# Optimization experiments

Hardware: AMD Instinct MI355X
Metric: run time of the kernel (lower is better)

Reference implementation:

```python
import math
import jax, jax.numpy as jnp
from jax import lax

D_MODEL = 2048
BATCH = 4
SEQ = 4096
DEPTH = 2

HEAD_DIM = 64
WA_HEADS = 12
WA_KV_HEADS = 4
WA_WIDTH = WA_HEADS * HEAD_DIM
WA_KV_WIDTH = WA_KV_HEADS * HEAD_DIM
WINDOW = 128
WA_BLOCK = 128
T5_BUCKETS = 32
T5_MAX_DIST = 128
ML_HEADS = 4
ML_HEAD_DIM = 128
ML_WIDTH = ML_HEADS * ML_HEAD_DIM
ML_CHUNK = 64
NA_HEADS = 12
NA_WIDTH = NA_HEADS * HEAD_DIM
GRID_W = 64
NA_KH_MAX = 8
NA_KW = 16

MIX_WIDTH = WA_WIDTH + ML_WIDTH + NA_WIDTH
IN_SIZES = (
    WA_WIDTH, WA_KV_WIDTH, WA_KV_WIDTH, WA_WIDTH,
    ML_WIDTH, ML_WIDTH, ML_WIDTH, ML_WIDTH, ML_WIDTH, 4 * ML_HEADS,
    NA_WIDTH, NA_WIDTH, NA_WIDTH, NA_WIDTH,
)
IN_WIDTH = sum(IN_SIZES)
DEEPNORM_ALPHA = (2 * DEPTH) ** 0.25
DEEPNORM_BETA = (8 * DEPTH) ** -0.25
LN_EPS = 1e-5


def layer_norm(x, g, b):
    xf = x.astype(jnp.float32)
    mu = jnp.mean(xf, axis=-1, keepdims=True)
    var = jnp.mean(jnp.square(xf - mu), axis=-1, keepdims=True)
    y = (xf - mu) * lax.rsqrt(var + LN_EPS) * g.astype(jnp.float32) + b.astype(jnp.float32)
    return y.astype(x.dtype)


def split_columns(u):
    pts = []
    acc = 0
    for s in IN_SIZES[:-1]:
        acc += s
        pts.append(acc)
    return jnp.split(u, pts, axis=-1)


def t5_bucket(rel):
    half = T5_BUCKETS // 2
    max_exact = half // 2
    ret = jnp.where(rel > 0, half, 0)
    n = jnp.abs(rel)
    nf = jnp.maximum(n, 1).astype(jnp.float32)
    large = max_exact + (jnp.log(nf / max_exact) / math.log(T5_MAX_DIST / max_exact)
                         * (half - max_exact)).astype(jnp.int32)
    large = jnp.minimum(large, half - 1)
    return ret + jnp.where(n < max_exact, n, large)


def window_gqa(q, k, v, t5_table, sink):
    B, S = q.shape[0], q.shape[1]
    blk = WA_BLOCK
    nb = S // blk
    G = WA_HEADS // WA_KV_HEADS
    qb = q.reshape(B, nb, blk, WA_KV_HEADS, G, HEAD_DIM)
    pad = ((0, 0), (blk, blk), (0, 0), (0, 0))
    kp = jnp.pad(k, pad).reshape(B, nb + 2, blk, WA_KV_HEADS, HEAD_DIM)
    vp = jnp.pad(v, pad).reshape(B, nb + 2, blk, WA_KV_HEADS, HEAD_DIM)
    kb = jnp.concatenate([kp[:, :-2], kp[:, 1:-1], kp[:, 2:]], axis=2)
    vb = jnp.concatenate([vp[:, :-2], vp[:, 1:-1], vp[:, 2:]], axis=2)
    s = jnp.einsum('bnqhgd,bnkhd->bnhgqk', qb, kb,
                   preferred_element_type=jnp.float32) * (HEAD_DIM ** -0.5)
    qi = jnp.arange(blk)
    kj = jnp.arange(3 * blk)
    rel = (kj[None, :] - blk) - qi[:, None]
    bias = t5_table.astype(jnp.float32)[t5_bucket(rel)]
    bias = bias.transpose(2, 0, 1).reshape(WA_KV_HEADS, G, blk, 3 * blk)
    key_pos = (jnp.arange(nb)[:, None] - 1) * blk + kj[None, :]
    in_seq = (key_pos >= 0) & (key_pos < S)
    valid = (jnp.abs(rel) <= WINDOW)[None] & in_seq[:, None, :]
    s = jnp.where(valid[None, :, None, None], s + bias[None, None], -jnp.inf)
    sk = sink.astype(jnp.float32).reshape(1, 1, WA_KV_HEADS, G, 1, 1)
    m = jnp.maximum(jnp.max(s, axis=-1, keepdims=True), sk)
    p = jnp.exp(s - m)
    den = jnp.sum(p, axis=-1, keepdims=True) + jnp.exp(sk - m)
    o = jnp.einsum('bnhgqk,bnkhd->bnqhgd', p / den, vb.astype(jnp.float32))
    return o.reshape(B, S, WA_HEADS * HEAD_DIM)


def mlstm_direction(q, k, v, i_pre, f_pre):
    B, H, S, d = q.shape
    L = ML_CHUNK
    nc = S // L
    q = q.reshape(B, H, nc, L, d) * (d ** -0.5)
    k = k.reshape(B, H, nc, L, d)
    v = v.reshape(B, H, nc, L, d)
    ig = i_pre.reshape(B, H, nc, L)
    b = jnp.cumsum(jax.nn.log_sigmoid(f_pre).reshape(B, H, nc, L), axis=-1)
    g = b[..., -1]
    a = g[..., None] - b + ig
    m_loc = jnp.max(a, axis=-1)
    w = jnp.exp(a - m_loc[..., None])
    C_loc = jnp.einsum('bhcs,bhcsd,bhcse->bhcde', w, v, k)
    n_loc = jnp.einsum('bhcs,bhcsd->bhcd', w, k)

    def step(carry, xs):
        C, n, m = carry
        g_c, m_l, C_l, n_l = xs
        m_new = jnp.maximum(g_c + m, m_l)
        sp = jnp.exp(g_c + m - m_new)
        sl = jnp.exp(m_l - m_new)
        C_new = sp[..., None, None] * C + sl[..., None, None] * C_l
        n_new = sp[..., None] * n + sl[..., None] * n_l
        return (C_new, n_new, m_new), (C, n, m)

    init = (jnp.zeros((B, H, d, d), jnp.float32), jnp.zeros((B, H, d), jnp.float32),
            jnp.zeros((B, H), jnp.float32))
    xs = (jnp.moveaxis(g, 2, 0), jnp.moveaxis(m_loc, 2, 0),
          jnp.moveaxis(C_loc, 2, 0), jnp.moveaxis(n_loc, 2, 0))
    _, (C_prev, n_prev, m_prev) = lax.scan(step, init, xs)
    C_prev = jnp.moveaxis(C_prev, 0, 2)
    n_prev = jnp.moveaxis(n_prev, 0, 2)
    m_prev = jnp.moveaxis(m_prev, 0, 2)

    D = b[..., :, None] - b[..., None, :] + ig[..., None, :]
    lower = jnp.tril(jnp.ones((L, L), dtype=bool))
    D = jnp.where(lower, D, -jnp.inf)
    m_inter = b + m_prev[..., None]
    m_t = jnp.maximum(m_inter, jnp.max(D, axis=-1))
    qk = jnp.einsum('bhctd,bhcsd->bhcts', q, k) * jnp.exp(D - m_t[..., None])
    inter_w = jnp.exp(m_inter - m_t)
    num = (jnp.einsum('bhcts,bhcsd->bhctd', qk, v)
           + inter_w[..., None] * jnp.einsum('bhcde,bhcte->bhctd', C_prev, q))
    den = jnp.sum(qk, axis=-1) + inter_w * jnp.einsum('bhcd,bhctd->bhct', n_prev, q)
    h = num / jnp.maximum(jnp.abs(den), jnp.exp(-m_t))[..., None]
    return h.reshape(B, H, S, d)


def mlstm_mixer(q, k, v, o_pre, if_pre, f_bias, norm_g):
    B, S = q.shape[0], q.shape[1]

    def heads(t):
        return t.reshape(B, S, ML_HEADS, ML_HEAD_DIM).transpose(0, 2, 1, 3).astype(jnp.float32)

    qh, kh, vh = heads(q), heads(k), heads(v)
    gates = if_pre.astype(jnp.float32).reshape(B, S, 4, ML_HEADS).transpose(2, 0, 3, 1)
    fb = f_bias.astype(jnp.float32)
    i_f, f_f = gates[0], gates[1] + fb[0][:, None]
    i_b, f_b = gates[2], gates[3] + fb[1][:, None]

    def rev(t):
        return jnp.flip(t, axis=2)

    h_f = mlstm_direction(qh, kh, vh, i_f, f_f)
    h_b = rev(mlstm_direction(rev(qh), rev(kh), rev(vh), rev(i_b), rev(f_b)))
    h = (h_f + h_b).transpose(0, 2, 1, 3)
    h = jax.nn.sigmoid(o_pre.astype(jnp.float32)).reshape(B, S, ML_HEADS, ML_HEAD_DIM) * h
    mu = jnp.mean(h, axis=-1, keepdims=True)
    var = jnp.mean(jnp.square(h - mu), axis=-1, keepdims=True)
    h = (h - mu) * lax.rsqrt(var + LN_EPS)
    return h.reshape(B, S, ML_WIDTH) * norm_g.astype(jnp.float32)


def neighbourhood_attn(q, k, v, rpb):
    B, S, H, dh = q.shape
    rows = S // GRID_W
    kh = min(NA_KH_MAX, rows)
    kw = NA_KW
    r = jnp.arange(rows)
    c = jnp.arange(GRID_W)
    row_start = jnp.clip(r - kh // 2, 0, rows - kh)
    key_rows = row_start[:, None] + jnp.arange(kh)[None, :]
    col_start = jnp.clip(c - kw // 2, 0, GRID_W - kw)
    col_ok = (c[None, :] >= col_start[:, None]) & (c[None, :] < col_start[:, None] + kw)
    qg = q.reshape(B, rows, GRID_W, H, dh)
    kg = k.reshape(B, rows, GRID_W, H, dh)[:, key_rows]
    vg = v.reshape(B, rows, GRID_W, H, dh)[:, key_rows]
    s = jnp.einsum('brchd,brkxhd->bhrckx', qg, kg,
                   preferred_element_type=jnp.float32) * (dh ** -0.5)
    dr_idx = (key_rows - r[:, None]) + NA_KH_MAX - 1
    dc_idx = jnp.clip(c[None, :] - c[:, None], -(kw - 1), kw - 1) + kw - 1
    bias = rpb.astype(jnp.float32)[:, dr_idx[:, None, :, None], dc_idx[None, :, None, :]]
    s = jnp.where(col_ok[None, None, None, :, None, :], s + bias[None], -jnp.inf)
    p = jax.nn.softmax(s.reshape(B, H, rows, GRID_W, kh * GRID_W), axis=-1)
    p = p.reshape(B, H, rows, GRID_W, kh, GRID_W)
    o = jnp.einsum('bhrckx,brkxhd->brchd', p, vg.astype(jnp.float32))
    return o.reshape(B, S, H * dh)


def hybrid_layer(x, w_in, b_in, w_out, b_out, ln_g, ln_b, t5_table, sink, f_bias, ml_norm_g, rpb):
    B, S, _ = x.shape
    u = jnp.matmul(x, w_in) + b_in
    (wa_q, wa_k, wa_v, wa_z, ml_q, ml_k, ml_v, ml_o, ml_z, ml_if,
     na_q, na_k, na_v, na_z) = split_columns(u)
    ya = window_gqa(wa_q.reshape(B, S, WA_HEADS, HEAD_DIM),
                    wa_k.reshape(B, S, WA_KV_HEADS, HEAD_DIM),
                    wa_v.reshape(B, S, WA_KV_HEADS, HEAD_DIM), t5_table, sink)
    yb = mlstm_mixer(ml_q, ml_k, ml_v, ml_o, ml_if, f_bias, ml_norm_g)
    yc = neighbourhood_attn(na_q.reshape(B, S, NA_HEADS, HEAD_DIM),
                            na_k.reshape(B, S, NA_HEADS, HEAD_DIM),
                            na_v.reshape(B, S, NA_HEADS, HEAD_DIM), rpb)
    y = jnp.concatenate([ya * jax.nn.silu(wa_z.astype(jnp.float32)),
                         yb * jax.nn.silu(ml_z.astype(jnp.float32)),
                         yc * jax.nn.silu(na_z.astype(jnp.float32))], axis=-1).astype(x.dtype)
    out = jnp.matmul(y, w_out) + b_out
    return layer_norm(DEEPNORM_ALPHA * x + out, ln_g, ln_b)


def setup_inputs(seed: int = 0) -> dict:
    key = jax.random.key(seed)
    ks = jax.random.split(key, 14)
    nrm = jax.random.normal
    f32 = jnp.float32
    x = nrm(ks[0], (BATCH, SEQ, D_MODEL), f32)
    emb_ln_g = 1.0 + 0.02 * nrm(ks[1], (D_MODEL,), f32)
    emb_ln_b = 0.02 * nrm(ks[2], (D_MODEL,), f32)
    w_in = nrm(ks[3], (DEPTH, D_MODEL, IN_WIDTH), f32) * (D_MODEL ** -0.5)
    b_in = 0.02 * nrm(ks[4], (DEPTH, IN_WIDTH), f32)
    w_out = nrm(ks[5], (DEPTH, MIX_WIDTH, D_MODEL), f32) * (MIX_WIDTH ** -0.5) * DEEPNORM_BETA
    b_out = 0.02 * nrm(ks[6], (DEPTH, D_MODEL), f32)
    ln_g = 1.0 + 0.02 * nrm(ks[7], (DEPTH, D_MODEL), f32)
    ln_b = 0.02 * nrm(ks[8], (DEPTH, D_MODEL), f32)
    t5_bias = 0.1 * nrm(ks[9], (T5_BUCKETS, WA_HEADS), f32)
    sink = 0.5 * nrm(ks[10], (DEPTH, WA_HEADS), f32)
    ml_f_bias = (jnp.linspace(3.0, 6.0, ML_HEADS, dtype=f32)[None, None, :]
                 + 0.1 * nrm(ks[11], (DEPTH, 2, ML_HEADS), f32))
    ml_norm_g = 1.0 + 0.02 * nrm(ks[12], (DEPTH, ML_WIDTH), f32)
    na_rpb = 0.1 * nrm(ks[13], (DEPTH, NA_HEADS, 2 * NA_KH_MAX - 1, 2 * NA_KW - 1), f32)
    return {"x": x, "emb_ln_g": emb_ln_g, "emb_ln_b": emb_ln_b, "w_in": w_in, "b_in": b_in,
            "w_out": w_out, "b_out": b_out, "ln_g": ln_g, "ln_b": ln_b, "t5_bias": t5_bias,
            "sink": sink, "ml_f_bias": ml_f_bias, "ml_norm_g": ml_norm_g, "na_rpb": na_rpb}


def reference(x, emb_ln_g, emb_ln_b, w_in, b_in, w_out, b_out, ln_g, ln_b, t5_bias,
              sink, ml_f_bias, ml_norm_g, na_rpb):
    h = layer_norm(x, emb_ln_g, emb_ln_b)
    for l in range(DEPTH):
        h = hybrid_layer(h, w_in[l], b_in[l], w_out[l], b_out[l], ln_g[l], ln_b[l],
                         t5_bias, sink[l], ml_f_bias[l], ml_norm_g[l], na_rpb[l])
    return h
```

## Files before the change

### kernel.hip

```cpp
#include <hip/hip_runtime.h>
#include <cstdio>
#include <cstdint>

#ifndef REP_P0
#define REP_P0 1
#endif
#ifndef REP_G1
#define REP_G1 1
#endif
#ifndef REP_M1
#define REP_M1 1
#endif
#ifndef REP_WA
#define REP_WA 1
#endif
#ifndef REP_NA
#define REP_NA 1
#endif
#ifndef REP_M3
#define REP_M3 1
#endif
#ifndef REP_GATES
#define REP_GATES 1
#endif
// ... 76 lines not shown
    for (int o = 1; o < 64; o <<= 1) { const float t = shi(v, lane - o); if (lane >= o) v += t; }
    return v;
}
__device__ __forceinline__ float scan_sum_down(float v, int lane) {
#pragma unroll
    for (int o = 1; o < 64; o <<= 1) { const float t = shi(v, lane + o); if (lane + o < 64) v += t; }
    return v;
}
__device__ __forceinline__ float scan_max_up(float v, int lane) {
#pragma unroll
    for (int o = 1; o < 64; o <<= 1) { const float t = shi(v, lane - o); if (lane >= o) v = fmaxf(v, t); }
    return v;
}
__device__ __forceinline__ float scan_max_down(float v, int lane) {
#pragma unroll
    for (int o = 1; o < 64; o <<= 1) { const float t = shi(v, lane + o); if (lane + o < 64) v = fmaxf(v, t); }
    return v;
}
__device__ __forceinline__ int t5_bucket(int rel) {
    const int n = rel < 0 ? -rel : rel; const int ret = rel > 0 ? 16 : 0;
    const int large = 8 + (n >= 12) + (n >= 16) + (n >= 23) + (n >= 32) + (n >= 46) + (n >= 64) + (n >= 91);
    return ret + (n < 8 ? n : large);
}
#define PIN16(a) asm volatile("" : "+v"(a[0]), "+v"(a[1]), "+v"(a[2]), "+v"(a[3]), "+v"(a[4]), "+v"(a[5]), "+v"(a[6]), "+v"(a[7]), "+v"(a[8]), "+v"(a[9]), "+v"(a[10]), "+v"(a[11]), "+v"(a[12]), "+v"(a[13]), "+v"(a[14]), "+v"(a[15]))
#define MFMA32(a, b, c) __builtin_amdgcn_mfma_f32_32x32x16_bf16((a), (b), (c), 0, 0, 0)
__device__ __forceinline__ bf16x8 pack8(const f32x16& x, int s) {
    u32x4 p; p.x = cvt_pk_bf16(x[8 * s], x[8 * s + 1]); p.y = cvt_pk_bf16(x[8 * s + 2], x[8 * s + 3]); p.z = cvt_pk_bf16(x[8 * s + 4], x[8 * s + 5]); p.w = cvt_pk_bf16(x[8 * s + 6], x[8 * s + 7]);
    return __builtin_bit_cast(bf16x8, p);
}
__device__ __forceinline__ f32x16 zero16() { f32x16 z;
#pragma unroll
    for (int i = 0; i < 16; ++i) z[i] = 0.f; return z; }

__device__ __forceinline__ size_t fm_off(int tok, int base, int sh, int col) { const int rho = col >> 3; return (size_t)((tok & ~31) + (rho >> sh)) * 6144 + base + (rho & ((1 << sh) - 1)) * 256 + (tok & 31) * 8; }
__device__ __forceinline__ size_t bqk_off(int tok, int col) { return fm_off(tok, 1792, 2, col); }
namespace pg8 {
constexpr int BM = 256, BK = 64, HALF = 128, HTB = HALF * BK * 2, STAGE_BYTES = 8 * HTB, NXCD = 8, WGM = 4;
__device__ __forceinline__ int lds_byte(int r, int c) { const int st = (r >> 4) * 2 + (c >> 5), rr = r & 15, cc = c & 31, ob = rr * 64 + cc * 2; return st * 1024 + (ob ^ (((ob >> 9) & 1) << 5)); }
__device__ __forceinline__ void stage_rc(int b, int& R, int& C) { const int st = b / 1024, sb = b % 1024, swz = sb ^ (((sb >> 9) & 1) << 5); R = (st >> 1) * 16 + swz / 64; C = (st & 1) * 32 + (swz % 64) / 2; }
__device__ __forceinline__ int perm32(int rho) { const int n = rho >> 4, i = rho & 15; return 8 * (i >> 2) + 4 * n + (i & 3); }

struct Unit { const char* a; const char* b; int pm, pn, kind; };

__device__ __forceinline__ bool tile_of(int i, int G, int c, int nM, int nN, int& pm, int& pn) {
    const int nwg = nM * nN; const long L = (long)i * G + c; if (L >= nwg) return false;
    int wgid = (int)L; { const int q = nwg / NXCD, r = nwg % NXCD, xcd = wgid % NXCD, off = wgid / NXCD; wgid = (xcd < r ? xcd * (q + 1) : r * (q + 1) + (xcd - r) * q) + off; }
    const int nig = WGM * nN, gid = wgid / nig, fm = gid * WGM, gsz = (nM - fm) < WGM ? (nM - fm) : WGM;
    pm = fm + ((wgid % nig) % gsz); pn = (wgid % nig) / gsz; return true;
}
constexpr size_t TSTEP = (size_t)256 * 2048 * 2;
struct Sched1 {
    const char* X; const char* W; int G, c;
    __device__ __forceinline__ bool next(int i, Unit& u) const {
        int pm, pn;
        if (G == 256) {
            if (i >= 8) return false;
            const int x = c & 7, k = c >> 3, j = i;
            if (i == 7) { if (c >= 128) return false; pm = 8 * x + (k & 7); pn = 28 + (k >> 3); }
            else if (j < 4) { pm = 16 * j + 4 * (x & 3) + (k & 3); pn = 8 * (x >> 2) + (k >> 2); }
            else if (j < 6) { pm = 32 * (j - 4) + 8 * (x & 3) + (k & 7); pn = 16 + 4 * (x >> 2) + (k >> 3); }
            else { pm = 8 * x + (k & 7); pn = 24 + (k >> 3); }
            if (pn >= 25) pn += 2;
        } else if (!tile_of(i, G, c, 64, 32, pm, pn)) return false;
        u.pm = pm; u.pn = pn;
        if (pn < 24) { u.kind = 0; u.a = X + (size_t)pm * TSTEP; u.b = W + (size_t)pn * TSTEP; }
        else { u.kind = 1; u.a = W + (size_t)pn * TSTEP; u.b = X + (size_t)pm * TSTEP; }
        return true;
    }
};
struct Sched2 {
    const char* Y; const char* W; int G, c;
    __device__ __forceinline__ bool next(int i, Unit& u) const {
        int pm, pn; if (!tile_of(i, G, c, 64, 8, pm, pn)) return false;
        u.pm = pm; u.pn = pn; u.kind = 2; u.a = Y + (size_t)pm * TSTEP; u.b = W + (size_t)pn * TSTEP; return true;
    }
};

struct Epi1 {
    static constexpr bool PERM = true;
    bf16* Unat; bf16* Ut; const float* bias;
    __device__ __forceinline__ void operator()(const f32x4 (&acc)[2][2][4][2], const Unit& u, int wr, int wc, int fr, int fq) const {
        if (u.kind == 0) {
            const bool fmaj = u.pn >= 7 && u.pn <= 14;
            const int fbase = u.pn <= 10 ? N_BQ : (u.pn <= 12 ? N_BO : N_BZ), frpr = u.pn <= 10 ? 2 : 1;
            const int row0 = u.pm * BM + wr * 64 + fr, col0 = u.pn * BM + wc * 32 + 8 * fq;
            f32x4 bv[2][2];
#pragma unroll
            for (int bj = 0; bj < 2; ++bj)
#pragma unroll
                for (int n = 0; n < 2; ++n) bv[bj][n] = *(const f32x4*)(bias + col0 + bj * HALF + 4 * n);
#pragma unroll
            for (int ai = 0; ai < 2; ++ai)
#pragma unroll
                for (int m = 0; m < 4; ++m) { const int row = row0 + ai * HALF + m * 16; bf16* rowp = Unat + (size_t)row * LDN + col0;
#pragma unroll
                    for (int bj = 0; bj < 2; ++bj) { const f32x4 v0 = acc[ai][bj][m][0] + bv[bj][0], v1 = acc[ai][bj][m][1] + bv[bj][1];
                        u32x4 w; w.x = cvt_pk_bf16(v0[0], v0[1]); w.y = cvt_pk_bf16(v0[2], v0[3]); w.z = cvt_pk_bf16(v1[0], v1[1]); w.w = cvt_pk_bf16(v1[2], v1[3]);
                        bf16* dst = fmaj ? Unat + fm_off(row, fbase, frpr, col0 + bj * HALF - fbase) : rowp + bj * HALF;
                        *(u32x4*)dst = w; } }
        } else {
            const int nrow0 = (u.pn - 24) * BM + wr * 64 + fr, tok0 = u.pm * BM + wc * 32 + 8 * fq;
#pragma unroll
            for (int ai = 0; ai < 2; ++ai)
#pragma unroll
                for (int m = 0; m < 4; ++m) { const int nr = nrow0 + ai * HALF + m * 16; const float bs = bias[6144 + nr]; bf16* rowp = Ut + (size_t)nr * M + tok0;
#pragma unroll
                    for (int bj = 0; bj < 2; ++bj) { const f32x4 v0 = acc[ai][bj][m][0] + bs, v1 = acc[ai][bj][m][1] + bs;
                        u32x4 w; w.x = cvt_pk_bf16(v0[0], v0[1]); w.y = cvt_pk_bf16(v0[2], v0[3]); w.z = cvt_pk_bf16(v1[0], v1[1]); w.w = cvt_pk_bf16(v1[2], v1[3]);
                        *(u32x4*)(rowp + bj * HALF) = w; } }
        }
    }
};
template <int L> struct Epi2 {
    static constexpr bool PERM = true;
    float* Tf; bf16* Tb; const float* bias; const float* srcf; const bf16* srcb; const float* stat; const float* gam; const float* bet; bf16* Tb_hi;
    __device__ __forceinline__ void operator()(const f32x4 (&acc)[2][2][4][2], const Unit& u, int wr, int wc, int fr, int fq) const {
        const int row0 = u.pm * BM + wr * 64 + fr, col0 = u.pn * BM + wc * 32 + 8 * fq;
        bf16* const Tbu = (Tb_hi && u.pm >= 32) ? Tb_hi - (size_t)8192 * DM : Tb;
        float mean[2][4], rs[2][4];
#pragma unroll
        for (int ai = 0; ai < 2; ++ai)
#pragma unroll
            for (int m = 0; m < 4; ++m) { mean[ai][m] = 0.f; rs[ai][m] = 0.f; }
#pragma unroll
        for (int bj = 0; bj < 2; ++bj) { const int c = col0 + bj * HALF;
            f32x4 g0 = {0.f, 0.f, 0.f, 0.f}, g1 = g0, b0 = *(const f32x4*)(bias + c), b1 = *(const f32x4*)(bias + c + 4);
#pragma unroll
            for (int ai = 0; ai < 2; ++ai)
#pragma unroll
                for (int m = 0; m < 4; ++m) { const size_t off = (size_t)(row0 + ai * HALF + m * 16) * DM + c;
                    f32x4 t0, t1;
// ... 386 lines not shown
}

constexpr int WA_K = 0, WA_V = 65536, WA_VSTR = 1032, WA_TB = WA_V + 64 * WA_VSTR  , WA_TBS = 320, WA_END = WA_TB + 3 * WA_TBS * 4;
static_assert(WA_END <= MISC_OFF, "WA LDS map");
__device__ __forceinline__ void wattn_item(Ctx& F, int item, int l) {
    const int b = item >> 6, kvh = (item >> 4) & 3, p = item & 15;
    const int tokb = b * SEQ, kpos0 = 256 * p - 128;
    LAS unsigned char* lds = F.lds;
    {
        u32x4 kr[8], vr[8];
        const int kc0 = F.tid >> 3, c = F.tid & 7;
#pragma unroll
        for (int j = 0; j < 8; ++j) { const int kk = kc0 + 64 * j; int pos = kpos0 + kk; pos = pos < 0 ? 0 : (pos > SEQ - 1 ? SEQ - 1 : pos);
            kr[j] = *(const u32x4*)(F.unat + (size_t)(tokb + pos) * LDN + N_AK + kvh * 64 + c * 8); }
        const int d0 = F.tid >> 6, cc = F.tid & 63;
        int vpos = kpos0 + cc * 8; vpos = vpos < 0 ? 0 : (vpos > SEQ - 8 ? SEQ - 8 : vpos);
#pragma unroll
        for (int j = 0; j < 8; ++j) vr[j] = *(const u32x4*)(F.ut + (size_t)(T_AV + kvh * 64 + d0 + 8 * j) * M + tokb + vpos);
#pragma unroll
        for (int j = 0; j < 8; ++j) { const int kk = kc0 + 64 * j; *(LAS u32x4*)(lds + WA_K + kk * 128 + ((c ^ ((kk >> 1) & 7)) << 4)) = kr[j]; }
#pragma unroll
        for (int j = 0; j < 8; ++j) { LAS unsigned char* dst = lds + WA_V + (d0 + 8 * j) * WA_VSTR + cc * 16;
            *(LAS u32x2*)dst = (u32x2){vr[j].x, vr[j].y}; *(LAS u32x2*)(dst + 8) = (u32x2){vr[j].z, vr[j].w}; }
    }
    LAS float* tbw = (LAS float*)(lds + WA_TB);
    for (int i = F.tid; i < 3 * WA_TBS; i += NTHR) { const int g = i / WA_TBS, idx = i % WA_TBS - 31; tbw[i] = (idx >= 0 && idx <= 256) ? F.t5[t5_bucket(idx - 128) * 12 + kvh * 3 + g] * LOG2E : -INFINITY; }
    const int qt = F.wave, r = F.lane & 31, h = F.lane >> 5, ql = 32 * qt + r;
    const int tokq = tokb + 256 * p + ql;
    unsigned bad[16];
#pragma unroll
    for (int i = 0; i < 16; ++i) bad[i] = (unsigned)(WA_TB + (crow(i, h) - r + 31) * 4);
    bf16x8 qf[4];
#pragma unroll
    for (int s = 0; s < 4; ++s) qf[s] = *(const bf16x8*)(F.unat + (size_t)tokq * LDN + N_AQ + (kvh * 3) * 64 + 16 * s + 8 * h);
    __syncthreads();
    const int dlo = (p == 0) ? ((4 - qt) > 0 ? (4 - qt) : 0) : 0;
    const int dhi = (p == 15) ? ((12 - qt) < 9 ? (12 - qt) : 9) : 9;
#pragma unroll 1
    for (int g = 0; g < 3; ++g) {
        const int head = kvh * 3 + g;
        bf16x8 qn[4];
        if (g < 2) {
#pragma unroll
            for (int s = 0; s < 4; ++s) qn[s] = *(const bf16x8*)(F.unat + (size_t)tokq * LDN + N_AQ + (head + 1) * 64 + 16 * s + 8 * h);
        } else {
#pragma unroll
            for (int s = 0; s < 4; ++s) qn[s] = qf[s];
        }
        const bf16* zp = F.unat + (size_t)tokq * LDN + N_AZ + head * 64 + 8 * h;
        u32x2 zz[8];
#pragma unroll
        for (int p = 0; p < 4; ++p) { const u32x4 q_ = *(const u32x4*)(zp + 16 * p); zz[2 * p] = (u32x2){q_.x, q_.y}; zz[2 * p + 1] = (u32x2){q_.z, q_.w}; }
        float m = F.sink[l * 12 + head] * LOG2E, lsum = h ? 0.f : 1.f;
        f32x16 O0 = zero16(), O1 = zero16();
        const unsigned goff = (unsigned)(g * WA_TBS * 4);
#pragma unroll
        for (int dt_ = 0; dt_ < 9; ++dt_) {
            if (dt_ >= dlo && dt_ < dhi) {
                const int kt = qt + dt_;
                f32x16 S = zero16();
                const int krow_ = kt * 32 + r;
#pragma unroll
                for (int s = 0; s < 4; ++s) { const bf16x8 kf = *(const LAS bf16x8*)(lds + WA_K + krow_ * 128 + (((2 * s + h) ^ ((krow_ >> 1) & 7)) << 4)); S = MFMA32(kf, qf[s], S); }
                float bs[16];
#pragma unroll
                for (int i = 0; i < 16; ++i) bs[i] = *(const LAS float*)(lds + (bad[i] + goff) + dt_ * 128);
                float mx = -INFINITY;
#pragma unroll
                for (int i = 0; i < 16; ++i) { const float sv = fmaf(S[i], C2A, bs[i]); S[i] = sv; mx = fmaxf(mx, sv); }
                if (__builtin_amdgcn_ballot_w64(mx > m + 6.f) != 0ull) {
                    mx = fmaxf(mx, shx(mx, 32, F.lane));
                    const float mn = fmaxf(m, mx), al = ex2(m - mn); m = mn; lsum *= al;
#pragma unroll
                    for (int i = 0; i < 16; ++i) { O0[i] *= al; O1[i] *= al; }
                }
#pragma unroll
                for (int i = 0; i < 16; ++i) { const float pv = ex2(S[i] - m); S[i] = pv; lsum += pv; }
                const bf16x8 pb0 = pack8(S, 0), pb1 = pack8(S, 1);
#pragma unroll
                for (int s2 = 0; s2 < 2; ++s2) {
                    const int kof = (kt * 32 + 16 * s2 + 4 * h) * 2;
                    const s16x4 a0 = *(const LAS s16x4*)(lds + WA_V + r * WA_VSTR + kof), a1 = *(const LAS s16x4*)(lds + WA_V + r * WA_VSTR + kof + 16);
                    const s16x4 c0 = *(const LAS s16x4*)(lds + WA_V + (32 + r) * WA_VSTR + kof), c1 = *(const LAS s16x4*)(lds + WA_V + (32 + r) * WA_VSTR + kof + 16);
                    const bf16x8 v0 = __builtin_shufflevector(a0, a1, 0, 1, 2, 3, 4, 5, 6, 7), v1 = __builtin_shufflevector(c0, c1, 0, 1, 2, 3, 4, 5, 6, 7);
                    O0 = MFMA32(v0, s2 ? pb1 : pb0, O0); O1 = MFMA32(v1, s2 ? pb1 : pb0, O1);
// ... 121 lines not shown
    pk0 = pv0 = pk1 = pv1 = (u32x4){0u, 0u, 0u, 0u};
#pragma unroll
    for (int s = 0; s < 4; ++s) qn[s] = (bf16x8){0, 0, 0, 0, 0, 0, 0, 0};
#pragma unroll 1
    for (int item = it0; item < it1; ++item) {
        int b, head, r0, rs0; na_decode(item, b, head, r0, rs0);
        const int bh = b * 12 + head, need_hi = (rs0 + 8) < 63 ? (rs0 + 8) : 63, tokb = b * SEQ;
        if (bh != have_bh) {
            NaRegs R;
#pragma unroll
            for (int jj = 0; jj < 9; ++jj) { const int gr = (rs0 + jj) < 63 ? (rs0 + jj) : 63; na_row_issue(F, b, head, gr, R.k[jj], R.v[jj]); }
#pragma unroll
            for (int jj = 0; jj < 9; ++jj) { if (rs0 + jj <= 63) na_row_commit(F, rs0 + jj, R.k[jj], R.v[jj]); }
            LAS float* tbw = (LAS float*)(lds + NA_TB);
            for (int i = F.tid; i < 465; i += NTHR) tbw[i] = F.rpb[(size_t)(l * 12 + head) * 465 + i] * LOG2E;
            have_bh = bh;
        } else {
            if (pf_n > 0) na_row_commit(F, pf_lo, pk0, pv0);
            if (pf_n > 1) na_row_commit(F, pf_lo + 1, pk1, pv1);
        }
        have_hi = need_hi;
        if (bh != tb_bh) { LDS_BARRIER(); tb_bh = bh; }
        { const LAS float* tb = (const LAS float*)(lds + NA_TB); const int jj = F.tid >> 8, kidx = (F.tid >> 5) & 7, dci = F.tid & 31;
          int rsq = r0 + jj - 4; rsq = rsq < 0 ? 0 : (rsq > 56 ? 56 : rsq); const int dr = rsq + kidx - (r0 + jj) + 7;
          ((LAS float*)(lds + NA_TI))[F.tid] = dci < 31 ? tb[dr * 31 + dci] : -INFINITY; }
        const int qrow = r0 + j; int rsj = qrow - 4; rsj = rsj < 0 ? 0 : (rsj > 56 ? 56 : rsj);
        const int tokq = tokb + qrow * 64 + qc;
        bf16x8 qf[4];
        if (have_qn) {
#pragma unroll
            for (int s = 0; s < 4; ++s) qf[s] = qn[s];
        } else {
#pragma unroll
            for (int s = 0; s < 4; ++s) qf[s] = *(const bf16x8*)(F.unat + (size_t)tokq * LDN + N_CQ + head * 64 + 16 * s + 8 * h);
        }
        const bf16* zp = F.unat + (size_t)tokq * LDN + N_CZ + head * 64 + 32 * khalf + 4 * h;
        u32x2 zz[4];
#pragma unroll
        for (int g4 = 0; g4 < 4; ++g4) zz[g4] = *(const u32x2*)(zp + 8 * g4);
        LDS_BARRIER();
        pf_n = 0; have_qn = false;
        if (item + 1 < it1) {
            int nb, nhead, nr0, nrs0; na_decode(item + 1, nb, nhead, nr0, nrs0);
            if (nb * 12 + nhead == bh) {
                const int nhi = (nrs0 + 8) < 63 ? (nrs0 + 8) : 63;
                pf_lo = have_hi + 1; pf_n = nhi - have_hi;
                if (pf_n > 0) na_row_issue(F, b, head, pf_lo, pk0, pv0);
                if (pf_n > 1) na_row_issue(F, b, head, pf_lo + 1, pk1, pv1);
            }
            const int ntokq = nb * SEQ + (nr0 + j) * 64 + qc;
#pragma unroll
            for (int s = 0; s < 4; ++s) qn[s] = *(const bf16x8*)(F.unat + (size_t)ntokq * LDN + N_CQ + nhead * 64 + 16 * s + 8 * h);
            have_qn = true;
        }
        float m = -1e30f, lsum = 0.f;
        f32x16 O0 = zero16(), O1 = zero16();
        if (ch == 0) na_tiles<0>(lds, qf, badf, badc, rsj, khalf, r, h, m, lsum, O0, O1); else na_tiles<1>(lds, qf, badf, badc, rsj, khalf, r, h, m, lsum, O0, O1);
        lsum += shx(lsum, 32, F.lane);
        LAS unsigned* xq = (LAS unsigned*)(lds + NA_X + qt * NA_XQ);
        LAS float* xf = (LAS float*)(lds + NA_X + qt * NA_XQ + 2048);
        bf16* yp = F.yb + (size_t)tokq * DM + 1280 + head * 64 + 32 * khalf + 4 * h;
        if (khalf == 1) {
#pragma unroll
            for (int i = 0; i < 8; ++i) xq[i * 64 + F.lane] = cvt_pk_bf16(O0[2 * i], O0[2 * i + 1]);
            xf[F.lane] = m; xf[64 + F.lane] = lsum;
        }
        LDS_BARRIER();
        float m2 = 0.f, l2 = 0.f; unsigned ox[8];
        if (khalf == 0) {
            m2 = xf[F.lane]; l2 = xf[64 + F.lane];
#pragma unroll
            for (int i = 0; i < 8; ++i) ox[i] = xq[i * 64 + F.lane];
        }
        LDS_BARRIER();
        if (khalf == 0) {
#pragma unroll
            for (int i = 0; i < 8; ++i) xq[i * 64 + F.lane] = cvt_pk_bf16(O1[2 * i], O1[2 * i + 1]);
            xf[F.lane] = m; xf[64 + F.lane] = lsum;
        }
        LDS_BARRIER();
        if (khalf == 1) {
            m2 = xf[F.lane]; l2 = xf[64 + F.lane];
#pragma unroll
            for (int i = 0; i < 8; ++i) ox[i] = xq[i * 64 + F.lane];
        }
        {
            const float mn = fmaxf(m, m2), a1 = ex2(m - mn), a2 = ex2(m2 - mn);
            const float inv = frcp(lsum * a1 + l2 * a2);
#pragma unroll
            for (int g4 = 0; g4 < 4; ++g4) {
                float o[4];
#pragma unroll
                for (int e = 0; e < 4; ++e) { const float mine = khalf ? O1[4 * g4 + e] : O0[4 * g4 + e]; const unsigned pw = ox[2 * g4 + (e >> 1)]; const float oth = (e & 1) ? bfhi(pw) : bflo(pw);
                    o[e] = (mine * a1 + oth * a2) * inv; }
                const u32x2 z2 = zz[g4];
                const float y0 = o[0] * silu(bflo(z2.x)), y1 = o[1] * silu(bfhi(z2.x)), y2 = o[2] * silu(bflo(z2.y)), y3 = o[3] * silu(bfhi(z2.y));
                u32x2 w; w.x = cvt_pk_bf16(y0, y1); w.y = cvt_pk_bf16(y2, y3); *(u32x2*)(yp + 8 * g4) = w; }
        }
    }
    __builtin_amdgcn_s_setprio(0);
    LDS_BARRIER();
}

__device__ __forceinline__ size_t cst_chunk(int cid, int c, int dt, int k, int r) { const int L = ((dt * 16 + k) * 32 + r) * 8; return ((size_t)((cid * 8 + (L >> 11)) * 64 + c)) * 2048 + (size_t)(L & 2047); }
__device__ __forceinline__ void m1_wave(Ctx& F, int wi, int l) {
    const int b = wi >> 9, head = (wi >> 7) & 3, c = (wi >> 1) & 63, dir = wi & 1;
    const int tok0 = b * SEQ + c * 64;
    const int lane = F.lane, r = lane & 31, h = lane >> 5;
    LAS float* wtab = (LAS float*)(F.lds + F.wave * 256);
    const float ig = F.gate[(size_t)(tok0 + lane) * 16 + (2 * dir) * 4 + head];
    const float fg = F.gate[(size_t)(tok0 + lane) * 16 + (2 * dir + 1) * 4 + head] + F.fbias[l * 8 + dir * 4 + head];
    const float lf = logsigmoid(fg);
    const float cs = dir == 0 ? scan_sum_up(lf, lane) : scan_sum_down(lf, lane);
    const float g = shi(cs, dir == 0 ? 63 : 0);
    const float a = g - cs + ig;
    const float mloc = wave_max(a, lane);
    const float w = fexp(a - mloc);
    wtab[lane] = w;
    LDS_WAIT();
    const int cid = dir * 16 + b * 4 + head;
    if (lane == 0) { F.gs[cid * 64 + c] = g; F.ml[cid * 64 + c] = mloc; }
    f32x4 wv[8];
#pragma unroll
    for (int s = 0; s < 4; ++s) { wv[2 * s] = *(const LAS f32x4*)(wtab + 16 * s + 4 * h); wv[2 * s + 1] = *(const LAS f32x4*)(wtab + 16 * s + 8 + 4 * h); }
    bf16x8 af[4][4];
    {
        bf16x8 kn[2][8];
#pragma unroll
        for (int T = 0; T < 2; ++T)
#pragma unroll
// ... 135 lines not shown
#pragma unroll
    for (int dir = 0; dir < 2; ++dir) {
        const LAS float* U = tab + dir * 64;
        const float Mt = tab[128 + dir * 64 + t], Bt = tab[256 + dir * 64 + t], mp = dir ? mpb : mpf;
        const LAS float* np = tab + 384 + dir * 128 + 8 * h;
        float nq = 0.f;
#pragma unroll
        for (int s = 0; s < 8; ++s) { const f32x4 n0 = *(const LAS f32x4*)(np + 16 * s), n1 = *(const LAS f32x4*)(np + 16 * s + 4); const u32x4 qq = __builtin_bit_cast(u32x4, qf[s]);
            nq += n0[0] * bflo(qq.x) + n0[1] * bfhi(qq.x) + n0[2] * bflo(qq.y) + n0[3] * bfhi(qq.y) + n1[0] * bflo(qq.z) + n1[1] * bfhi(qq.z) + n1[2] * bflo(qq.w) + n1[3] * bfhi(qq.w); }
        nq += shx(nq, 32, lane);
        interw[dir] = fexp(mp - Mt) * QS;
        float den = 0.f;
#pragma unroll
        for (int st = 0; st < 2; ++st) {
            f32x16 P;
#pragma unroll
            for (int g4 = 0; g4 < 4; ++g4) { const f32x4 uu = *(const LAS f32x4*)(U + 32 * st + 8 * g4 + 4 * h);
#pragma unroll
                for (int e = 0; e < 4; ++e) { const int sp = 32 * st + 8 * g4 + 4 * h + e; const bool ok = dir ? (sp >= t) : (sp <= t);
                    const float wgt = ok ? fexp(uu[e] - Mt) : 0.f; const float pv = (st ? S1[4 * g4 + e] : S0[4 * g4 + e]) * QS * wgt; P[4 * g4 + e] = pv; den += pv; } }
            pb[dir][2 * st] = pack8(P, 0); pb[dir][2 * st + 1] = pack8(P, 1);
        }
        den += shx(den, 32, lane);
        den += nq * interw[dir];
        inv[dir] = frcp(fmaxf(fabsf(den), fexp(-(Bt + Mt))));
    }
    bf16x8 cfa[8], cfb[8]; s16x4 vv[8]; u32x2 og[4];
    int ro = r, ho = h; asm volatile("" : "+v"(ro), "+v"(ho));
    const int to = 32 * tt + ro;
#define M3_LOADC(dst, dir, dt) do { SCHED_FENCE(); { const bf16* cp = F.cst + cst_chunk((dir ? cidb : cidf), c, (dt), ho, ro); \
        _Pragma("unroll") for (int s = 0; s < 8; ++s) dst[s] = *(const bf16x8*)(cp + ((s & 3) * 2 * 256) + (s >> 2) * ((size_t)64 * 2048)); } SCHED_FENCE(); } while (0)
#define M3_LOADV(dt) do { SCHED_FENCE(); { const bf16* vp = F.ut + (size_t)(T_BV + head * 128 + 32 * (dt) + ro) * M + tok0 + 8 * ho; \
        _Pragma("unroll") for (int ks = 0; ks < 4; ++ks) { const u32x4 q_ = *(const u32x4*)(vp + 16 * ks); vv[2 * ks] = __builtin_bit_cast(s16x4, (u32x2){q_.x, q_.y}); vv[2 * ks + 1] = __builtin_bit_cast(s16x4, (u32x2){q_.z, q_.w}); } } \
        { _Pragma("unroll") for (int p = 0; p < 2; ++p) { const u32x4 q_ = *(const u32x4*)(F.unat + fm_off(tok0 + to, N_BO, 1, head * 128 + 32 * (dt) + 16 * p + 8 * ho)); og[2 * p] = (u32x2){q_.x, q_.y}; og[2 * p + 1] = (u32x2){q_.z, q_.w}; } } SCHED_FENCE(); } while (0)
    M3_LOADC(cfa, 0, 0); M3_LOADV(0);
    float s1 = 0.f, s2 = 0.f;
#pragma unroll 1
    for (int dt = 0; dt < 4; ++dt) {
        f32x16 H;
#pragma unroll
        for (int ks = 0; ks < 4; ++ks) {
            const u32x2 lo = __builtin_bit_cast(u32x2, vv[2 * ks]), hi = __builtin_bit_cast(u32x2, vv[2 * ks + 1]);
            const auto sx = __builtin_amdgcn_permlane32_swap(lo.x, hi.x, false, false), sy = __builtin_amdgcn_permlane32_swap(lo.y, hi.y, false, false);
            vv[2 * ks] = __builtin_bit_cast(s16x4, (u32x2){sx[0], sy[0]}); vv[2 * ks + 1] = __builtin_bit_cast(s16x4, (u32x2){sx[1], sy[1]}); }
        {
            f32x16 X = zero16();
#pragma unroll
            for (int s = 0; s < 8; ++s) X = MFMA32(cfa[s], qf[s], X);
            M3_LOADC(cfb, 1, dt);
            const float iw = interw[0];
#pragma unroll
            for (int i = 0; i < 16; ++i) X[i] *= iw;
#pragma unroll
            for (int ks = 0; ks < 4; ++ks) X = MFMA32(__builtin_shufflevector(vv[2 * ks], vv[2 * ks + 1], 0, 1, 2, 3, 4, 5, 6, 7), pb[0][ks], X);
            const float iv = inv[0];
#pragma unroll
            for (int i = 0; i < 16; ++i) H[i] = X[i] * iv;
        }
        {
            f32x16 X = zero16();
#pragma unroll
            for (int s = 0; s < 8; ++s) X = MFMA32(cfb[s], qf[s], X);
            if (dt < 3) M3_LOADC(cfa, 0, dt + 1);
            const float iw = interw[1];
#pragma unroll
            for (int i = 0; i < 16; ++i) X[i] *= iw;
#pragma unroll
            for (int ks = 0; ks < 4; ++ks) X = MFMA32(__builtin_shufflevector(vv[2 * ks], vv[2 * ks + 1], 0, 1, 2, 3, 4, 5, 6, 7), pb[1][ks], X);
            const float iv = inv[1];
#pragma unroll
            for (int i = 0; i < 16; ++i) H[i] += X[i] * iv;
        }
#pragma unroll
        for (int p = 0; p < 2; ++p) { const auto sx = __builtin_amdgcn_permlane32_swap(og[2 * p].x, og[2 * p + 1].x, false, false), sy = __builtin_amdgcn_permlane32_swap(og[2 * p].y, og[2 * p + 1].y, false, false);
            og[2 * p] = (u32x2){sx[0], sy[0]}; og[2 * p + 1] = (u32x2){sx[1], sy[1]}; }
#pragma unroll
        for (int g4 = 0; g4 < 4; ++g4) { const u32x2 oo = og[g4];
            H[4 * g4] *= sigm(bflo(oo.x)); H[4 * g4 + 1] *= sigm(bfhi(oo.x)); H[4 * g4 + 2] *= sigm(bflo(oo.y)); H[4 * g4 + 3] *= sigm(bfhi(oo.y)); }
        if (dt < 3) M3_LOADV(dt + 1);
#pragma unroll
        for (int i = 0; i < 16; ++i) { s1 += H[i]; s2 += H[i] * H[i]; hb[(dt * 16 + i) * 64 + lane] = H[i]; }
    }
#undef M3_LOADC
#undef M3_LOADV
    s1 += shx(s1, 32, lane); s2 += shx(s2, 32, lane);
    const float mean = s1 * (1.f / 128.f), var = fmaxf(s2 * (1.f / 128.f) - mean * mean, 0.f), rstd = __builtin_amdgcn_rsqf(var + LN_EPS);
    LDS_WAIT();
    int rz = r, hz = h; asm volatile("" : "+v"(rz), "+v"(hz)); const int tz = 32 * tt + rz;
    bf16* yp = F.yb + (size_t)(tok0 + tz) * DM + 768 + head * 128 + 8 * hz;
    const float* ng = F.norm_g + l * 512 + head * 128 + 4 * hz;
#pragma unroll 1
    for (int half = 0; half < 2; ++half) {
        u32x4 zq[4]; u32x2 zz[8]; f32x4 gn[8];
#pragma unroll
        for (int p = 0; p < 4; ++p) zq[p] = *(const u32x4*)(F.unat + fm_off(tok0 + tz, N_BZ, 1, head * 128 + 16 * (4 * half + p) + 8 * hz));
#pragma unroll
        for (int i = 0; i < 8; ++i) gn[i] = *(const f32x4*)(ng + 8 * (8 * half + i));
#pragma unroll
        for (int p = 0; p < 4; ++p) { const auto sx = __builtin_amdgcn_permlane32_swap(zq[p].x, zq[p].z, false, false), sy = __builtin_amdgcn_permlane32_swap(zq[p].y, zq[p].w, false, false);
            zz[2 * p] = (u32x2){sx[0], sy[0]}; zz[2 * p + 1] = (u32x2){sx[1], sy[1]}; }
        u32x2 wy[8];
#pragma unroll
        for (int i = 0; i < 8; ++i) { const int ii = 8 * half + i;
            const float h0 = hb[(4 * ii) * 64 + lane], h1 = hb[(4 * ii + 1) * 64 + lane], h2 = hb[(4 * ii + 2) * 64 + lane], h3 = hb[(4 * ii + 3) * 64 + lane];
            const float y0 = (h0 - mean) * rstd * gn[i][0] * silu(bflo(zz[i].x)), y1 = (h1 - mean) * rstd * gn[i][1] * silu(bfhi(zz[i].x));
            const float y2 = (h2 - mean) * rstd * gn[i][2] * silu(bflo(zz[i].y)), y3 = (h3 - mean) * rstd * gn[i][3] * silu(bfhi(zz[i].y));
            wy[i].x = cvt_pk_bf16(y0, y1); wy[i].y = cvt_pk_bf16(y2, y3); }
#pragma unroll
        for (int p = 0; p < 4; ++p) { const auto sx = __builtin_amdgcn_permlane32_swap(wy[2 * p].x, wy[2 * p + 1].x, false, false), sy = __builtin_amdgcn_permlane32_swap(wy[2 * p].y, wy[2 * p + 1].y, false, false);
            u32x4 o; o.x = sx[0]; o.y = sy[0]; o.z = sx[1]; o.w = sy[1]; *(u32x4*)(yp + 16 * (4 * half + p)) = o; }
    }
    LDS_WAIT();
}

__global__ void __launch_bounds__(NTHR, 2) mega(Args args) {
    extern __shared__ __attribute__((aligned(16))) unsigned char lds_raw[];
    LAS unsigned char* const ldsb = (LAS unsigned char*)lds_raw;
    const int wave_s = __builtin_amdgcn_readfirstlane((int)threadIdx.x >> 6);
#define TID_NOW() ([&]() { unsigned z_ = 0u; asm volatile("" : "+v"(z_)); return wave_s * 64 + (int)__builtin_amdgcn_mbcnt_hi(~0u, __builtin_amdgcn_mbcnt_lo(~0u, z_)); }())
#define MAKE_CTX() MAKE_CTX_L(1)
#define MAKE_CTX_L(lyr) Ctx F; { const int l_ = (lyr); auto kp_ = __builtin_amdgcn_kernarg_segment_ptr(); asm volatile("" : "+s"(kp_)); \
    const __attribute__((address_space(4))) Args* ap_ = (const __attribute__((address_space(4))) Args*)kp_; \
    F.lds = ldsb; { int tid_ = TID_NOW(); asm volatile("" : "+v"(tid_)); F.tid = tid_; } F.lane = F.tid & 63; F.wave = wave_s; F.G = gridDim.x; F.bid = blockIdx.x; \
    F.x = ap_->in[0]; F.emb_g = ap_->in[1]; F.emb_b = ap_->in[2]; F.w_in = ap_->in[3]; F.b_in = ap_->in[4]; F.w_out = ap_->in[5]; F.b_out = ap_->in[6]; \
    F.ln_g = ap_->in[7]; F.ln_b = ap_->in[8]; F.t5 = ap_->in[9]; F.sink = ap_->in[10]; F.fbias = ap_->in[11]; F.norm_g = ap_->in[12]; F.rpb = ap_->in[13]; \
    F.out = ap_->out; F.ws = ap_->ws; \
    F.hby = (bf16*)(F.ws + WS_HBY); F.yb = l_ == 0 ? (bf16*)F.out : F.hby; F.unat = (bf16*)(F.ws + WS_UNAT); F.ut = (bf16*)(F.ws + WS_UT); F.cst = (bf16*)(F.ws + WS_CST); F.nst = (float*)(F.ws + WS_NST); \
    F.gs = (float*)(F.ws + WS_SCAL); F.ml = F.gs + 2048; F.mprev = F.gs + 4096; F.gate = (float*)(F.ws + WS_GATE); F.stat = (float*)(F.ws + WS_SCAL + 65536); }
// ... 105 lines not shown
```

Measured before the change: 1.573 ms.

## Store attention and neighbourhood Q/Z projections in fragment-major layout

Generalises the fragment-major offset helper to arbitrary rows-per-row counts via a template and extends the fragment-major store in the input-projection epilogue to the windowed-attention Q/Z and neighbourhood-attention Q/Z column blocks. The consumer kernels now read those operands with fragment-major offsets, and the NA output gate and store path use permlane32 swaps to produce 16-byte stores. The aim is to coalesce per-token scattered loads in the WA and NA kernels, at the cost of more index arithmetic and cross-lane shuffles in the epilogues.

Measured after the change: 1.563 ms. About the same (-0.6%).

```diff
diff --git a/kernel.hip b/kernel.hip
--- a/kernel.hip
+++ b/kernel.hip
@@ -132,8 +132,8 @@
 #pragma unroll
     for (int i = 0; i < 16; ++i) z[i] = 0.f; return z; }
 
-__device__ __forceinline__ size_t fm_off(int tok, int base, int sh, int col) { const int rho = col >> 3; return (size_t)((tok & ~31) + (rho >> sh)) * 6144 + base + (rho & ((1 << sh) - 1)) * 256 + (tok & 31) * 8; }
-__device__ __forceinline__ size_t bqk_off(int tok, int col) { return fm_off(tok, 1792, 2, col); }
+template <int RPR> __device__ __forceinline__ size_t fm_off(int tok, int base, int col) { const int rho = col >> 3; return (size_t)((tok & ~31) + rho / RPR) * 6144 + base + (rho % RPR) * 256 + (tok & 31) * 8; }
+__device__ __forceinline__ size_t bqk_off(int tok, int col) { return fm_off<4>(tok, 1792, col); }
 namespace pg8 {
 constexpr int BM = 256, BK = 64, HALF = 128, HTB = HALF * BK * 2, STAGE_BYTES = 8 * HTB, NXCD = 8, WGM = 4;
 __device__ __forceinline__ int lds_byte(int r, int c) { const int st = (r >> 4) * 2 + (c >> 5), rr = r & 15, cc = c & 31, ob = rr * 64 + cc * 2; return st * 1024 + (ob ^ (((ob >> 9) & 1) << 5)); }
@@ -181,8 +181,10 @@
     bf16* Unat; bf16* Ut; const float* bias;
     __device__ __forceinline__ void operator()(const f32x4 (&acc)[2][2][4][2], const Unit& u, int wr, int wc, int fr, int fq) const {
         if (u.kind == 0) {
-            const bool fmaj = u.pn >= 7 && u.pn <= 14;
-            const int fbase = u.pn <= 10 ? N_BQ : (u.pn <= 12 ? N_BO : N_BZ), frpr = u.pn <= 10 ? 2 : 1;
+            const bool fmaj = u.pn != 3 && !(u.pn >= 18 && u.pn <= 20);
+            int fbase, frpr;
+            if (u.pn < 3) { fbase = N_AQ; frpr = 3; } else if (u.pn < 7) { fbase = N_AZ; frpr = 3; } else if (u.pn < 11) { fbase = N_BQ; frpr = 4; } else if (u.pn < 13) { fbase = N_BO; frpr = 2; }
+            else if (u.pn < 15) { fbase = N_BZ; frpr = 2; } else if (u.pn < 18) { fbase = N_CQ; frpr = 3; } else { fbase = N_CZ; frpr = 3; }
             const int row0 = u.pm * BM + wr * 64 + fr, col0 = u.pn * BM + wc * 32 + 8 * fq;
             f32x4 bv[2][2];
 #pragma unroll
@@ -196,7 +198,8 @@
 #pragma unroll
                     for (int bj = 0; bj < 2; ++bj) { const f32x4 v0 = acc[ai][bj][m][0] + bv[bj][0], v1 = acc[ai][bj][m][1] + bv[bj][1];
                         u32x4 w; w.x = cvt_pk_bf16(v0[0], v0[1]); w.y = cvt_pk_bf16(v0[2], v0[3]); w.z = cvt_pk_bf16(v1[0], v1[1]); w.w = cvt_pk_bf16(v1[2], v1[3]);
-                        bf16* dst = fmaj ? Unat + fm_off(row, fbase, frpr, col0 + bj * HALF - fbase) : rowp + bj * HALF;
+                        const int fc = col0 + bj * HALF - fbase;
+                        bf16* dst = !fmaj ? rowp + bj * HALF : Unat + (frpr == 3 ? fm_off<3>(row, fbase, fc) : frpr == 4 ? fm_off<4>(row, fbase, fc) : fm_off<2>(row, fbase, fc));
                         *(u32x4*)dst = w; } }
         } else {
             const int nrow0 = (u.pn - 24) * BM + wr * 64 + fr, tok0 = u.pm * BM + wc * 32 + 8 * fq;
@@ -649,7 +652,7 @@
     for (int i = 0; i < 16; ++i) bad[i] = (unsigned)(WA_TB + (crow(i, h) - r + 31) * 4);
     bf16x8 qf[4];
 #pragma unroll
-    for (int s = 0; s < 4; ++s) qf[s] = *(const bf16x8*)(F.unat + (size_t)tokq * LDN + N_AQ + (kvh * 3) * 64 + 16 * s + 8 * h);
+    for (int s = 0; s < 4; ++s) qf[s] = *(const bf16x8*)(F.unat + fm_off<3>(tokq, N_AQ, (kvh * 3) * 64 + 16 * s + 8 * h));
     __syncthreads();
     const int dlo = (p == 0) ? ((4 - qt) > 0 ? (4 - qt) : 0) : 0;
     const int dhi = (p == 15) ? ((12 - qt) < 9 ? (12 - qt) : 9) : 9;
@@ -659,15 +662,14 @@
         bf16x8 qn[4];
         if (g < 2) {
 #pragma unroll
-            for (int s = 0; s < 4; ++s) qn[s] = *(const bf16x8*)(F.unat + (size_t)tokq * LDN + N_AQ + (head + 1) * 64 + 16 * s + 8 * h);
+            for (int s = 0; s < 4; ++s) qn[s] = *(const bf16x8*)(F.unat + fm_off<3>(tokq, N_AQ, (head + 1) * 64 + 16 * s + 8 * h));
         } else {
 #pragma unroll
             for (int s = 0; s < 4; ++s) qn[s] = qf[s];
         }
-        const bf16* zp = F.unat + (size_t)tokq * LDN + N_AZ + head * 64 + 8 * h;
         u32x2 zz[8];
 #pragma unroll
-        for (int p = 0; p < 4; ++p) { const u32x4 q_ = *(const u32x4*)(zp + 16 * p); zz[2 * p] = (u32x2){q_.x, q_.y}; zz[2 * p + 1] = (u32x2){q_.z, q_.w}; }
+        for (int p = 0; p < 4; ++p) { const u32x4 q_ = *(const u32x4*)(F.unat + fm_off<3>(tokq, N_AZ, head * 64 + 16 * p + 8 * h)); zz[2 * p] = (u32x2){q_.x, q_.y}; zz[2 * p + 1] = (u32x2){q_.z, q_.w}; }
         float m = F.sink[l * 12 + head] * LOG2E, lsum = h ? 0.f : 1.f;
         f32x16 O0 = zero16(), O1 = zero16();
         const unsigned goff = (unsigned)(g * WA_TBS * 4);
@@ -855,12 +857,11 @@
             for (int s = 0; s < 4; ++s) qf[s] = qn[s];
         } else {
 #pragma unroll
-            for (int s = 0; s < 4; ++s) qf[s] = *(const bf16x8*)(F.unat + (size_t)tokq * LDN + N_CQ + head * 64 + 16 * s + 8 * h);
-        }
-        const bf16* zp = F.unat + (size_t)tokq * LDN + N_CZ + head * 64 + 32 * khalf + 4 * h;
+            for (int s = 0; s < 4; ++s) qf[s] = *(const bf16x8*)(F.unat + fm_off<3>(tokq, N_CQ, head * 64 + 16 * s + 8 * h));
+        }
         u32x2 zz[4];
 #pragma unroll
-        for (int g4 = 0; g4 < 4; ++g4) zz[g4] = *(const u32x2*)(zp + 8 * g4);
+        for (int p = 0; p < 2; ++p) { const u32x4 q_ = *(const u32x4*)(F.unat + fm_off<3>(tokq, N_CZ, head * 64 + 32 * khalf + 16 * p + 8 * h)); zz[2 * p] = (u32x2){q_.x, q_.y}; zz[2 * p + 1] = (u32x2){q_.z, q_.w}; }
         LDS_BARRIER();
         pf_n = 0; have_qn = false;
         if (item + 1 < it1) {
@@ -873,7 +874,7 @@
             }
             const int ntokq = nb * SEQ + (nr0 + j) * 64 + qc;
 #pragma unroll
-            for (int s = 0; s < 4; ++s) qn[s] = *(const bf16x8*)(F.unat + (size_t)ntokq * LDN + N_CQ + nhead * 64 + 16 * s + 8 * h);
+            for (int s = 0; s < 4; ++s) qn[s] = *(const bf16x8*)(F.unat + fm_off<3>(ntokq, N_CQ, nhead * 64 + 16 * s + 8 * h));
             have_qn = true;
         }
         float m = -1e30f, lsum = 0.f;
@@ -882,7 +883,7 @@
         lsum += shx(lsum, 32, F.lane);
         LAS unsigned* xq = (LAS unsigned*)(lds + NA_X + qt * NA_XQ);
         LAS float* xf = (LAS float*)(lds + NA_X + qt * NA_XQ + 2048);
-        bf16* yp = F.yb + (size_t)tokq * DM + 1280 + head * 64 + 32 * khalf + 4 * h;
+        bf16* yp = F.yb + (size_t)tokq * DM + 1280 + head * 64 + 32 * khalf + 8 * h;
         if (khalf == 1) {
 #pragma unroll
             for (int i = 0; i < 8; ++i) xq[i * 64 + F.lane] = cvt_pk_bf16(O0[2 * i], O0[2 * i + 1]);
@@ -911,6 +912,10 @@
             const float mn = fmaxf(m, m2), a1 = ex2(m - mn), a2 = ex2(m2 - mn);
             const float inv = frcp(lsum * a1 + l2 * a2);
 #pragma unroll
+            for (int p = 0; p < 2; ++p) { const auto sx = __builtin_amdgcn_permlane32_swap(zz[2 * p].x, zz[2 * p + 1].x, false, false), sy = __builtin_amdgcn_permlane32_swap(zz[2 * p].y, zz[2 * p + 1].y, false, false);
+                zz[2 * p] = (u32x2){sx[0], sy[0]}; zz[2 * p + 1] = (u32x2){sx[1], sy[1]}; }
+            u32x2 wy[4];
+#pragma unroll
             for (int g4 = 0; g4 < 4; ++g4) {
                 float o[4];
 #pragma unroll
@@ -918,7 +923,10 @@
                     o[e] = (mine * a1 + oth * a2) * inv; }
                 const u32x2 z2 = zz[g4];
                 const float y0 = o[0] * silu(bflo(z2.x)), y1 = o[1] * silu(bfhi(z2.x)), y2 = o[2] * silu(bflo(z2.y)), y3 = o[3] * silu(bfhi(z2.y));
-                u32x2 w; w.x = cvt_pk_bf16(y0, y1); w.y = cvt_pk_bf16(y2, y3); *(u32x2*)(yp + 8 * g4) = w; }
+                wy[g4].x = cvt_pk_bf16(y0, y1); wy[g4].y = cvt_pk_bf16(y2, y3); }
+#pragma unroll
+            for (int p = 0; p < 2; ++p) { const auto sx = __builtin_amdgcn_permlane32_swap(wy[2 * p].x, wy[2 * p + 1].x, false, false), sy = __builtin_amdgcn_permlane32_swap(wy[2 * p].y, wy[2 * p + 1].y, false, false);
+                u32x4 o4; o4.x = sx[0]; o4.y = sy[0]; o4.z = sx[1]; o4.w = sy[1]; *(u32x4*)(yp + 16 * p) = o4; }
         }
     }
     __builtin_amdgcn_s_setprio(0);
@@ -1120,7 +1128,7 @@
         _Pragma("unroll") for (int s = 0; s < 8; ++s) dst[s] = *(const bf16x8*)(cp + ((s & 3) * 2 * 256) + (s >> 2) * ((size_t)64 * 2048)); } SCHED_FENCE(); } while (0)
 #define M3_LOADV(dt) do { SCHED_FENCE(); { const bf16* vp = F.ut + (size_t)(T_BV + head * 128 + 32 * (dt) + ro) * M + tok0 + 8 * ho; \
         _Pragma("unroll") for (int ks = 0; ks < 4; ++ks) { const u32x4 q_ = *(const u32x4*)(vp + 16 * ks); vv[2 * ks] = __builtin_bit_cast(s16x4, (u32x2){q_.x, q_.y}); vv[2 * ks + 1] = __builtin_bit_cast(s16x4, (u32x2){q_.z, q_.w}); } } \
-        { _Pragma("unroll") for (int p = 0; p < 2; ++p) { const u32x4 q_ = *(const u32x4*)(F.unat + fm_off(tok0 + to, N_BO, 1, head * 128 + 32 * (dt) + 16 * p + 8 * ho)); og[2 * p] = (u32x2){q_.x, q_.y}; og[2 * p + 1] = (u32x2){q_.z, q_.w}; } } SCHED_FENCE(); } while (0)
+        { _Pragma("unroll") for (int p = 0; p < 2; ++p) { const u32x4 q_ = *(const u32x4*)(F.unat + fm_off<2>(tok0 + to, N_BO, head * 128 + 32 * (dt) + 16 * p + 8 * ho)); og[2 * p] = (u32x2){q_.x, q_.y}; og[2 * p + 1] = (u32x2){q_.z, q_.w}; } } SCHED_FENCE(); } while (0)
     M3_LOADC(cfa, 0, 0); M3_LOADV(0);
     float s1 = 0.f, s2 = 0.f;
 #pragma unroll 1
@@ -1181,7 +1189,7 @@
     for (int half = 0; half < 2; ++half) {
         u32x4 zq[4]; u32x2 zz[8]; f32x4 gn[8];
 #pragma unroll
-        for (int p = 0; p < 4; ++p) zq[p] = *(const u32x4*)(F.unat + fm_off(tok0 + tz, N_BZ, 1, head * 128 + 16 * (4 * half + p) + 8 * hz));
+        for (int p = 0; p < 4; ++p) zq[p] = *(const u32x4*)(F.unat + fm_off<2>(tok0 + tz, N_BZ, head * 128 + 16 * (4 * half + p) + 8 * hz));
 #pragma unroll
         for (int i = 0; i < 8; ++i) gn[i] = *(const f32x4*)(ng + 8 * (8 * half + i));
 #pragma unroll
```
